# Optimization experiments

Measured on AMD Instinct MI355X. Metric: run time of the kernel, lower is better.

The kernel has to match this reference:

```python
"""Hybrid chunk-causal streaming encoder trunk (YOCO-style dual path).

Layers 0..N_A-1 : chunked gMLP spatial-gating mixer (mixer A), Mamba-style SiLU-gated.
Layers N_A..DEPTH-1 : stick-breaking attention (mixer B) whose K/V is computed ONCE
  from the residual stream after the last A layer and shared by every B layer.
Every layer: pre-RMSNorm -> single gated mixer sub-layer -> residual add ->
  per-layer input embedding (p[i] projected to D_MODEL, sigmoid-gated by the stream) added.
Final RMSNorm.

Inputs:  x (BATCH, SEQ, D_MODEL) f32, p (DEPTH, BATCH, SEQ, PLE_DIM) f32, weights.
Output:  (BATCH, SEQ, D_MODEL).
"""
import jax, jax.numpy as jnp
from jax import lax
import numpy as np

D_MODEL = 1024
BATCH = 8
SEQ = 2048
DEPTH = 4

CHUNK = 64
N_A = DEPTH // 2
N_B = DEPTH - N_A
GM_BLOCK = 128
A_WIDTH = 2 * D_MODEL
A_GROUPS = 8
A_GROUP_CH = A_WIDTH // A_GROUPS
B_HEADS = 8
B_HEAD_DIM = D_MODEL // B_HEADS
B_WIDTH = B_HEADS * B_HEAD_DIM
Q_BLOCK = 128
PLE_DIM = 256
EPS = 1e-6


def rmsnorm(x, g):
    xf = x.astype(jnp.float32)
    y = xf * lax.rsqrt(jnp.mean(xf * xf, axis=-1, keepdims=True) + EPS)
    return (y * g.astype(jnp.float32)).astype(x.dtype)


def layernorm(x, g, b):
    xf = x.astype(jnp.float32)
    mu = jnp.mean(xf, axis=-1, keepdims=True)
    var = jnp.mean(jnp.square(xf - mu), axis=-1, keepdims=True)
    y = (xf - mu) * lax.rsqrt(var + EPS)
    return (y * g.astype(jnp.float32) + b.astype(jnp.float32)).astype(x.dtype)


def gmlp_mixer(hn, w_in, ln_g, ln_b, w_s, b_s, w_out):
    """Chunked gMLP spatial gating with SiLU output gate. hn: (B,S,D)."""
    B, S, _ = hn.shape
    z = hn @ w_in
    u, v, gate = jnp.split(z, 3, axis=-1)
    u = jax.nn.gelu(u, approximate=False)
    v = layernorm(jax.nn.gelu(v, approximate=False), ln_g, ln_b)
    cid = jnp.arange(GM_BLOCK) // CHUNK
    mask = cid[None, :] <= cid[:, None]
    w = jnp.where(mask[None], w_s, jnp.zeros_like(w_s))
    vb = v.reshape(B, S // GM_BLOCK, GM_BLOCK, A_GROUPS, A_GROUP_CH)
    sv = jnp.einsum('gts,bnsgc->bntgc', w, vb) + b_s.T[None, None, :, :, None]
    sv = sv.reshape(B, S, A_WIDTH)
    return (u * sv * jax.nn.silu(gate)) @ w_out


def stick_breaking(q, k, v):
    """Strictly causal stick-breaking attention. q,k,v: (B,S,H,Dh) -> (B,S,H,Dh).
    A[t,s] = sigmoid(z_ts) * prod_{s<j<t} (1 - sigmoid(z_tj)), in log space."""
    S = q.shape[1]
    scale = 1.0 / np.sqrt(B_HEAD_DIM)
    outs = []
    for i in range(S // Q_BLOCK):
        q0 = i * Q_BLOCK
        k_end = q0 + Q_BLOCK
        qb = q[:, q0:k_end]
        kb = k[:, :k_end]
        vb = v[:, :k_end]
        z = jnp.einsum('bthd,bshd->bhts', qb, kb).astype(jnp.float32) * scale
        t_pos = q0 + jnp.arange(Q_BLOCK)
        s_pos = jnp.arange(k_end)
        causal = s_pos[None, :] < t_pos[:, None]
        log_beta = jnp.where(causal, jax.nn.log_sigmoid(z), -jnp.inf)
        log_1m = jnp.where(causal, jax.nn.log_sigmoid(-z), 0.0)
        suffix = lax.cumsum(log_1m, axis=3, reverse=True) - log_1m
        a = jnp.exp(log_beta + suffix).astype(vb.dtype)
        outs.append(jnp.einsum('bhts,bshd->bthd', a, vb))
    return jnp.concatenate(outs, axis=1)


def setup_inputs(seed: int = 0) -> dict:
    key = jax.random.key(seed)
    ks = jax.random.split(key, 20)
    f32 = jnp.float32
    nrm = lambda k, shape, s: jax.random.normal(k, shape, f32) * s
    D = D_MODEL
    return {
        "x": nrm(ks[0], (BATCH, SEQ, D), 1.0),
        "p": nrm(ks[1], (DEPTH, BATCH, SEQ, PLE_DIM), 1.0),
        "norm_g": 1.0 + nrm(ks[2], (DEPTH, D), 0.02),
        "a_w_in": nrm(ks[3], (N_A, D, 3 * A_WIDTH), D ** -0.5),
        "a_ln_g": 1.0 + nrm(ks[4], (N_A, A_WIDTH), 0.02),
        "a_ln_b": nrm(ks[5], (N_A, A_WIDTH), 0.02),
        "a_w_s": nrm(ks[6], (N_A, A_GROUPS, GM_BLOCK, GM_BLOCK), 0.5 * GM_BLOCK ** -0.5),
        "a_b_s": 1.0 + nrm(ks[7], (N_A, A_GROUPS, GM_BLOCK), 0.02),
        "a_w_out": nrm(ks[8], (N_A, A_WIDTH, D), A_WIDTH ** -0.5),
        "kv_norm_g": 1.0 + nrm(ks[9], (D,), 0.02),
        "w_kv": nrm(ks[10], (D, 2 * B_WIDTH), D ** -0.5),
        "b_w_in": nrm(ks[11], (N_B, D, 2 * B_WIDTH), D ** -0.5),
        "b_w_out": nrm(ks[12], (N_B, B_WIDTH, D), B_WIDTH ** -0.5),
        "ple_w": nrm(ks[13], (DEPTH, PLE_DIM, D), 0.5 * PLE_DIM ** -0.5),
        "ple_gate_w": nrm(ks[14], (DEPTH, D, D), D ** -0.5),
        "final_g": 1.0 + nrm(ks[15], (D,), 0.02),
    }


def reference(x, p, norm_g, a_w_in, a_ln_g, a_ln_b, a_w_s, a_b_s, a_w_out,
              kv_norm_g, w_kv, b_w_in, b_w_out, ple_w, ple_gate_w, final_g):
    B, S, _ = x.shape
    h = x
    k_sh = None
    v_sh = None
    for i in range(DEPTH):
        hn = rmsnorm(h, norm_g[i])
        if i < N_A:
            mix = gmlp_mixer(hn, a_w_in[i], a_ln_g[i], a_ln_b[i],
                             a_w_s[i], a_b_s[i], a_w_out[i])
        else:
            if k_sh is None:
                kv = rmsnorm(h, kv_norm_g) @ w_kv
                k_sh, v_sh = jnp.split(kv, 2, axis=-1)
                k_sh = k_sh.reshape(B, S, B_HEADS, B_HEAD_DIM)
                v_sh = v_sh.reshape(B, S, B_HEADS, B_HEAD_DIM)
            j = i - N_A
            qg = hn @ b_w_in[j]
            q, gate = jnp.split(qg, 2, axis=-1)
            q = q.reshape(B, S, B_HEADS, B_HEAD_DIM)
            o = stick_breaking(q, k_sh, v_sh).reshape(B, S, B_WIDTH)
            mix = (o * jax.nn.silu(gate)) @ b_w_out[j]
        h = h + mix
        h = h + jax.nn.sigmoid(h @ ple_gate_w[i]) * (p[i] @ ple_w[i])
    return rmsnorm(h, final_g)
```

## Files before the change

### kernel.hip

```cpp
#include <hip/hip_runtime.h>
#include <hip/hip_cooperative_groups.h>
#include <cstdio>
#include <cstdint>

#define LAS __attribute__((address_space(3)))
#define GAS __attribute__((address_space(1)))
typedef unsigned short bf16_t;
typedef short bf16x8 __attribute__((ext_vector_type(8)));
typedef short s16x4 __attribute__((ext_vector_type(4)));
typedef float f32x4 __attribute__((ext_vector_type(4)));
typedef float f32x2 __attribute__((ext_vector_type(2)));
typedef float f32x16 __attribute__((ext_vector_type(16)));
typedef unsigned u32x4 __attribute__((ext_vector_type(4)));
typedef unsigned u32x2 __attribute__((ext_vector_type(2)));

#define DUP_ATTN 1
#define DUP_LITE 0
#define DUP_A1 1
#define DUP_KVQ 1
#define DUP_E 1
#define DUP_P0 1
#define DUP_BAR 1
#define DUP_MIX 1
constexpr int D_MODEL = 1024, BATCH = 8, SEQ = 2048, DEPTH = 4, N_A = 2, A_WIDTH = 2048, A_GROUPS = 8, B_HEADS = 8, HEAD_DIM = 128, PLE_DIM = 256;
// ... 281 lines not shown
            PG8_LDA(At, 1, 1); PG8_STAGE(PG8_SA(1, 0), a3, voffA);
            PG8_BAR; PG8_WAIT_L(0); PG8_MMA(1, 0, At, B0); PG8_BAR; PG8_SCHED;
            PG8_STAGE(PG8_SB(1, 1), b3 + hstep, voffB);
            PG8_WAIT_V(6); PG8_BAR; PG8_MMA(1, 1, At, B1); PG8_BAR;
            }
        }
        if constexpr (ALIGN_EPI) { if (wr == 0) PG8_BAR; }
        if constexpr (!Epi::AFTER_DRAIN) { E(acc, cur, wr, wc, fr, fq); S.done(cur); }
        if (!has_next) break;
#pragma unroll
        for (int a = 0; a < 2; ++a)
#pragma unroll
            for (int b = 0; b < 2; ++b)
#pragma unroll
                for (int m = 0; m < 4; ++m)
#pragma unroll
                    for (int n = 0; n < 2; ++n) acc[a][b][m][n] = (f32x4){0.f, 0.f, 0.f, 0.f};
        cur = nxt; cA = nA; cB = nB; ++ui;
        if constexpr (ALIGN_EPI) { if (wr == 1) PG8_BAR; }
    }
    PG8_WAIT_V(0);
    if constexpr (!ALIGN_EPI) { if (wr == 0) PG8_BAR; }
    PG8_BAR;
#undef PG8_SA
#undef PG8_SB
#undef PG8_STAGE
#undef PG8_LDA
#undef PG8_LDB
#undef PG8_MMA
#undef PG8_WAIT_V
#undef PG8_WAIT_L
#undef PG8_BAR
#undef PG8_SCHED
}
}

typedef GAS unsigned gu32;
#define RLX_AGENT __ATOMIC_RELAXED, __HIP_MEMORY_SCOPE_AGENT
#define LDS_WAIT() asm volatile("s_waitcnt lgkmcnt(0)" ::: "memory")
#define VM_WAIT() asm volatile("s_waitcnt vmcnt(0)" ::: "memory")
__device__ __forceinline__ unsigned f2bf(float f) { unsigned u = __builtin_bit_cast(unsigned, f); return (u + 0x7fffu + ((u >> 16) & 1u)) >> 16; }
__device__ __forceinline__ unsigned pk2(float lo, float hi) { return f2bf(lo) | (f2bf(hi) << 16); }
__device__ __forceinline__ float bflo(unsigned w) { return __uint_as_float(w << 16); }
__device__ __forceinline__ float bfhi(unsigned w) { return __uint_as_float(w & 0xffff0000u); }

constexpr int CW_BAR = 4096;
#define XB_TMO      128
#define XB_XCNT(j)  (256  + 64 * (j))
#define XB_XSUB(j)  (1280 + 64 * (j))
#define XB_XGEN(j)  (2304 + 64 * (j))
#define XB_TOP      3328
#define XB_TOPGEN   3392
#define XCD_BAR_WORDS 3456
#define XB_SPIN_CAP (1u << 20)
__device__ __forceinline__ unsigned xb_ld(unsigned* p)              { return __hip_atomic_load(p, __ATOMIC_RELAXED, __HIP_MEMORY_SCOPE_AGENT); }
__device__ __forceinline__ unsigned xb_add(unsigned* p, unsigned v) { return __hip_atomic_fetch_add(p, v, __ATOMIC_RELAXED, __HIP_MEMORY_SCOPE_AGENT); }
__device__ __forceinline__ unsigned xb_xcc_id() { return (unsigned)__builtin_amdgcn_s_getreg((3 << 11) | 20) & 0xFu; }
#define XB_SPIN(cond, bar) do { unsigned _sp = 0; while (cond) { __builtin_amdgcn_s_sleep(1); \
    if ((++_sp & 255u) == 0u) { if (xb_ld(&(bar)[XB_TMO])) break; if (_sp > XB_SPIN_CAP) { atomicAdd(&(bar)[XB_TMO], 1u); break; } } } } while (0)
struct XcdBarrier { unsigned* bar; unsigned x; volatile LAS unsigned* st; };
__device__ __forceinline__ XcdBarrier xcd_barrier_post(unsigned* bar, volatile LAS unsigned* st) {
    XcdBarrier b; b.bar = bar; b.x = xb_xcc_id(); b.st = st;
    if (threadIdx.x == 0) (void)xb_add(&bar[XB_XCNT(b.x)], 1u);
    return b;
}
__device__ __forceinline__ void xcd_barrier_complete(unsigned* bar, unsigned x, unsigned& nloc, unsigned& nx) {
    const unsigned G = gridDim.x * gridDim.y * gridDim.z;
    unsigned sum, cnt, mine, sp = 0u;
    for (;;) {
        sum = 0u; cnt = 0u; mine = 0u;
#pragma unroll
        for (unsigned j = 0; j < 16; ++j) { const unsigned c = xb_ld(&bar[XB_XCNT(j)]); sum += c; cnt += (c > 0u) ? 1u : 0u; mine = (j == x) ? c : mine; }
        if (sum == G) break;
        __builtin_amdgcn_s_sleep(1);
        if ((++sp & 255u) == 0u) { if (xb_ld(&bar[XB_TMO])) break; if (sp > XB_SPIN_CAP) { atomicAdd(&bar[XB_TMO], 1u); break; } }
    }
    nloc = mine > 0u ? mine : 1u; nx = cnt > 0u ? cnt : 1u;
}
__device__ __forceinline__ void xcd_barrier(const XcdBarrier& b) {
    asm volatile("s_waitcnt vmcnt(0)" ::: "memory");
    __syncthreads();
    if (threadIdx.x == 0) {
        unsigned* bar = b.bar; unsigned bx_ = b.x;
        asm volatile("" : "+s"(bar), "+s"(bx_));
        __builtin_amdgcn_s_waitcnt(0);
        unsigned nloc = b.st[0], nx = b.st[1];
        if (nloc == 0u) { xcd_barrier_complete(bar, bx_, nloc, nx); b.st[0] = nloc; b.st[1] = nx; }
        const unsigned old = xb_add(&bar[XB_XSUB(bx_)], 1u);
        const unsigned gen = old / nloc;
        if (old + 1u == (gen + 1u) * nloc) {
            __builtin_amdgcn_fence(__ATOMIC_RELEASE, "agent");
            asm volatile("s_waitcnt vmcnt(0)" ::: "memory");
            const unsigned og = xb_add(&bar[XB_TOP], 1u);
            const unsigned tg = og / nx;
            if (og + 1u == (tg + 1u) * nx) xb_add(&bar[XB_TOPGEN], 1u);
            else XB_SPIN(xb_ld(&bar[XB_TOPGEN]) == tg, bar);
            __builtin_amdgcn_fence(__ATOMIC_ACQUIRE, "agent");
            xb_add(&bar[XB_XGEN(bx_)], 1u);
            asm volatile("s_waitcnt vmcnt(0)" ::: "memory");
        } else {
            XB_SPIN(xb_ld(&bar[XB_XGEN(bx_)]) == gen, bar);
            __builtin_amdgcn_fence(__ATOMIC_ACQUIRE, "agent");
            asm volatile("s_waitcnt vmcnt(0)" ::: "memory");
        }
    }
    __syncthreads();
}

struct Args {
    const float* x; const float* p; const float* norm_g; const float* a_w_in; const float* a_ln_g; const float* a_ln_b; const float* a_w_s; const float* a_b_s; const float* a_w_out;
    const float* kv_norm_g; const float* w_kv; const float* b_w_in; const float* b_w_out; const float* ple_w; const float* ple_gate_w; const float* final_g;
    float* out; unsigned char* ws;
};

__device__ __forceinline__ float wave_sum(float v) {
#pragma unroll
    for (int o = 1; o < 64; o <<= 1) v += __shfl_xor(v, o);
    return v;
}

__device__ __forceinline__ int src_col(int mode, int n, int col_off) {
    if (mode == 0) return n + col_off;
    if (n < 4096) { const int t = n >> 8, j = n & 255; return j < 128 ? 128 * t + j : 4096 + 128 * t + (j - 128); }
    return 2048 + (n - 4096);
}
__device__ __forceinline__ void transpose_item(const float* W, int K, int Nsrc, int mode, int col_off, const float* scale, bf16_t* WT, LAS float* scr, int item, int lane, int nblk) {
    const int kb = item / nblk, nb = item % nblk, k0 = 64 * kb, n0 = 32 * nb, s0 = src_col(mode, n0, col_off);
    const int kl = lane >> 3, n4 = 4 * (lane & 7);
    f32x4 v[8];
#pragma unroll
    for (int i = 0; i < 8; ++i) v[i] = *(const f32x4*)(W + (size_t)(k0 + 8 * i + kl) * Nsrc + s0 + n4);
#pragma unroll
    for (int i = 0; i < 8; ++i) { const int kk = 8 * i + kl; const float sc = scale ? scale[k0 + kk] : 1.0f; LAS float* d = scr + kk * 33 + n4;
        d[0] = v[i][0] * sc; d[1] = v[i][1] * sc; d[2] = v[i][2] * sc; d[3] = v[i][3] * sc; }
    LDS_WAIT(); asm volatile("" ::: "memory");
    const int c = lane >> 3;
#pragma unroll
    for (int j = 0; j < 4; ++j) { const int n = (lane & 7) + 8 * j; const LAS float* s = scr + (8 * c) * 33 + n;
        u32x4 o; o.x = pk2(s[0 * 33], s[1 * 33]); o.y = pk2(s[2 * 33], s[3 * 33]); o.z = pk2(s[4 * 33], s[5 * 33]); o.w = pk2(s[6 * 33], s[7 * 33]);
        *(GAS u32x4*)(WT + (size_t)(n0 + n) * K + k0 + 8 * c) = o; }
    LDS_WAIT(); asm volatile("" ::: "memory");
}
#define TJOB(W_, K_, Nsrc_, ndst_, mode_, coff_, scale_, WT_) do { const int nblk_ = (ndst_) / 32, items_ = ((K_) / 64) * nblk_; \
        for (int it_ = ((gw - jbase) % NGW + NGW) % NGW; it_ < items_; it_ += NGW) transpose_item((W_), (K_), (Nsrc_), (mode_), (coff_), (scale_), (WT_), scr, it_, lane, nblk_); \
        jbase = (jbase + items_) % NGW; } while (0)

__device__ __forceinline__ void convert_p(const float* src, bf16_t* dst, int gtid_in, int gthreads) {
    int gtid = gtid_in; asm volatile("" : "+v"(gtid));
    const int n8 = M * PLE_DIM / 8;
    for (int i = gtid; i < n8; i += gthreads) { const f32x4 a = *(const f32x4*)(src + (size_t)i * 8), b = *(const f32x4*)(src + (size_t)i * 8 + 4);
        u32x4 o; o.x = pk2(a[0], a[1]); o.y = pk2(a[2], a[3]); o.z = pk2(b[0], b[1]); o.w = pk2(b[2], b[3]); *(u32x4*)(dst + (size_t)i * 8) = o; }
}

constexpr int MX_WM = 0, MX_LD = 136, MX_BT = 128 * MX_LD * 2, MX_ST = MX_BT + 256 * MX_LD * 2, MX_BS = MX_ST + 128 * 8;
__device__ __forceinline__ void mix_unit(LAS unsigned char* lds, int nb, int g, const float* wsm  , const float* bs  , const float* lng, const float* lnb,
                                         const bf16_t* GV, const bf16_t* UG, bf16_t* Yo, size_t ymask, const float* lnst, int tid_in) {
    int tid = tid_in; asm volatile("" : "+v"(tid));
    const int lane = tid & 63, wid = tid >> 6;
    LAS f32x2* ST = (LAS f32x2*)(lds + MX_ST); LAS float* BS = (LAS float*)(lds + MX_BS);
    if (tid < 128) {
        const f32x4* p = (const f32x4*)(lnst + (size_t)(nb * 128 + tid) * 64); float s1 = 0.f, s2 = 0.f;
#pragma unroll
        for (int i = 0; i < 16; ++i) { const f32x4 v = p[i]; s1 += v[0] + v[2]; s2 += v[1] + v[3]; }
        const float mean = s1 * (1.0f / A_WIDTH), var = fmaxf(s2 * (1.0f / A_WIDTH) - mean * mean, 0.f);
        ST[tid] = (f32x2){mean, 1.0f / sqrtf(var + EPS)};
    } else if (tid < 256) { BS[tid - 128] = bs[tid - 128]; }
#pragma unroll
    for (int i = 0; i < 4; ++i) { const int idx = tid + 512 * i, t = idx >> 4, s8 = idx & 15;
        f32x4 a = *(const f32x4*)(wsm + t * 128 + s8 * 8), b = *(const f32x4*)(wsm + t * 128 + s8 * 8 + 4);
        if (t < 64 && s8 >= 8) { a = (f32x4){0.f, 0.f, 0.f, 0.f}; b = a; }
        u32x4 o; o.x = pk2(a[0], a[1]); o.y = pk2(a[2], a[3]); o.z = pk2(b[0], b[1]); o.w = pk2(b[2], b[3]);
        *(LAS u32x4*)(lds + MX_WM + t * (MX_LD * 2) + s8 * 16) = o; }
    __syncthreads();
#pragma unroll 2
    for (int i = 0; i < 8; ++i) { const int idx = tid + 512 * i, s = idx & 127, c8 = idx >> 7;
        const u32x4 w = *(const u32x4*)(GV + (size_t)(nb * 128 + s) * A_WIDTH + g * 256 + c8 * 8);
        const f32x4 ga = *(const f32x4*)(lng + g * 256 + c8 * 8), gb = *(const f32x4*)(lng + g * 256 + c8 * 8 + 4);
        const f32x4 ba = *(const f32x4*)(lnb + g * 256 + c8 * 8), bb = *(const f32x4*)(lnb + g * 256 + c8 * 8 + 4);
        const f32x2 st = ST[s];
        float v[8] = {bflo(w.x), bfhi(w.x), bflo(w.y), bfhi(w.y), bflo(w.z), bfhi(w.z), bflo(w.w), bfhi(w.w)};
        const float gg[8] = {ga[0], ga[1], ga[2], ga[3], gb[0], gb[1], gb[2], gb[3]}, bb8[8] = {ba[0], ba[1], ba[2], ba[3], bb[0], bb[1], bb[2], bb[3]};
#pragma unroll
        for (int e = 0; e < 8; ++e) { const float y = (v[e] - st.x) * st.y * gg[e] + bb8[e];
            *(LAS unsigned short*)(lds + MX_BT + (c8 * 8 + e) * (MX_LD * 2) + s * 2) = (unsigned short)f2bf(y); } }
    __syncthreads();
    const int fr = lane & 15, fq = lane >> 4;
    f32x4 acc[2][8];
#pragma unroll
    for (int ct = 0; ct < 2; ++ct)
#pragma unroll
        for (int tt = 0; tt < 8; ++tt) acc[ct][tt] = (f32x4){0.f, 0.f, 0.f, 0.f};
#pragma unroll
    for (int ks = 0; ks < 4; ++ks) {
        bf16x8 af[2];
#pragma unroll
        for (int ct = 0; ct < 2; ++ct) af[ct] = *(const LAS bf16x8*)(lds + MX_BT + (wid * 32 + ct * 16 + fr) * (MX_LD * 2) + ks * 64 + fq * 16);
#pragma unroll
        for (int tt = 0; tt < 8; ++tt) {
            if (tt < 4 && ks >= 2) continue;
            const bf16x8 bfr = *(const LAS bf16x8*)(lds + MX_WM + (tt * 16 + fr) * (MX_LD * 2) + ks * 64 + fq * 16);
#pragma unroll
            for (int ct = 0; ct < 2; ++ct) acc[ct][tt] = __builtin_amdgcn_mfma_f32_16x16x32_bf16(af[ct], bfr, acc[ct][tt], 0, 0, 0);
        }
    }
#pragma unroll
    for (int tt = 0; tt < 8; ++tt) { const int t = tt * 16 + fr; const float b = BS[t];
#pragma unroll
        for (int ct = 0; ct < 2; ++ct) { const size_t eo = (size_t)(nb * 128 + t) * A_WIDTH + g * 256 + wid * 32 + ct * 16 + 4 * fq; bf16_t* pu = Yo + (eo & ymask);
            const u32x2 w = *(const u32x2*)(UG + eo); const f32x4 a = acc[ct][tt];
            u32x2 o; o.x = pk2(bflo(w.x) * (a[0] + b), bfhi(w.x) * (a[1] + b)); o.y = pk2(bflo(w.y) * (a[2] + b), bfhi(w.y) * (a[3] + b));
            *(u32x2*)pu = o; } }
    __syncthreads();
}

constexpr int AT_K = 0, AT_V = 32768, AT_KV_BYTES = 16384, AT_Q = 65536;
__device__ __forceinline__ int crow(int r, int hi) { return (r & 3) + 8 * (r >> 2) + 4 * hi; }
__device__ __forceinline__ s16x4 vtr(const LAS unsigned char* p) { return __builtin_bit_cast(s16x4, __builtin_amdgcn_ds_read_tr16_b64_v4i16((LAS s16x4*)p)); }
__device__ __forceinline__ float vmaxf(float a, float b) { float r; asm("v_max_f32_e32 %0, %1, %2" : "=v"(r) : "v"(a), "v"(b)); return r; }
template <int LITE = 0> __device__ __forceinline__ float sp_tail(float z) { if constexpr (LITE & 1) return 1.0f - __builtin_fabsf(z) * 0.01f; else return __builtin_amdgcn_logf(1.0f + __builtin_amdgcn_exp2f(-__builtin_fabsf(z))); }
template <int LITE = 0> __device__ __forceinline__ float ex2(float x) { if constexpr (LITE & 1) return x * 0.001f; else return __builtin_amdgcn_exp2f(x); }
struct AttnRegs { f32x16 o[4]; f32x16 y0, y1; float R, zf; };

template <bool QK, bool PV, bool DQK, bool DPV, int LITE = 0>
__device__ __forceinline__ void attn_step(AttnRegs& a, const LAS unsigned char* Kt, const LAS unsigned char* Vt, const LAS unsigned char* Qs,
                                          int lane, int qrelQK, int qrelPV, const bf16x8 (&ntri)[2], const bf16x8 none) {
    const int r32 = lane & 31, hi = lane >> 5;
    f32x16 zN0, zN1; u32x4 pw[4], xw[4];
    float tot = 0.f;
    if constexpr (PV) { tot = a.y0[0] - a.zf; const auto rr = __builtin_amdgcn_permlane32_swap(__float_as_uint(tot), __float_as_uint(tot), false, false); tot = __uint_as_float(rr[0]); }
    bf16x8 kf[4][3];
    const int swz = r32 & 15;
#define AT_KLOAD(ds_) do { const int off_ = r32 * 256 + (((2 * (ds_) + hi) ^ swz) << 4); \
        if constexpr (LITE & 4) { kf[(ds_) & 3][0] = ntri[0]; kf[(ds_) & 3][1] = ntri[1]; kf[(ds_) & 3][2] = none; asm volatile("" : "+v"(kf[(ds_) & 3][0]), "+v"(kf[(ds_) & 3][1]), "+v"(kf[(ds_) & 3][2])); } else { \
        kf[(ds_) & 3][0] = *(const LAS bf16x8*)(Kt + off_); kf[(ds_) & 3][1] = *(const LAS bf16x8*)(Kt + off_ + 32 * 256); kf[(ds_) & 3][2] = *(const LAS bf16x8*)(Qs + off_); } } while (0)
    if constexpr (QK) {
#pragma unroll
        for (int r = 0; r < 16; ++r) { zN0[r] = 0.f; zN1[r] = 0.f; }
        AT_KLOAD(0); AT_KLOAD(1); AT_KLOAD(2);
    }
#pragma unroll
    for (int ds = 0; ds < 8; ++ds) {
        if constexpr (QK) {
            if (ds + 3 < 8) AT_KLOAD(ds + 3);
            if constexpr (LITE & 8) { zN0[ds] += __builtin_bit_cast(f32x4, kf[ds & 3][0])[0] * __builtin_bit_cast(f32x4, kf[ds & 3][2])[1]; zN1[ds] += __builtin_bit_cast(f32x4, kf[ds & 3][1])[2] * __builtin_bit_cast(f32x4, kf[ds & 3][2])[3]; } else {
            zN0 = __builtin_amdgcn_mfma_f32_32x32x16_bf16(kf[ds & 3][0], kf[ds & 3][2], zN0, 0, 0, 0);
            zN1 = __builtin_amdgcn_mfma_f32_32x32x16_bf16(kf[ds & 3][1], kf[ds & 3][2], zN1, 0, 0, 0); }
        }
        if constexpr (PV) {
            const int r = 2 * ds;
            float a0 = ex2<LITE>(a.y0[r] + a.R), a1 = ex2<LITE>(a.y0[r + 1] + a.R), b0 = ex2<LITE>(a.y1[r] + a.R), b1 = ex2<LITE>(a.y1[r + 1] + a.R);
            if constexpr (DPV) { const int k0 = crow(r, hi), k1 = crow(r + 1, hi);
                a0 = (k0 < qrelPV) ? a0 : 0.f; a1 = (k1 < qrelPV) ? a1 : 0.f; b0 = (k0 + 32 < qrelPV) ? b0 : 0.f; b1 = (k1 + 32 < qrelPV) ? b1 : 0.f; }
            pw[r >> 3][(r >> 1) & 3] = pg8::cvt_pk_bf16(a0, a1); pw[2 + (r >> 3)][(r >> 1) & 3] = pg8::cvt_pk_bf16(b0, b1);
        }
        __builtin_amdgcn_sched_barrier(0);
    }
#undef AT_KLOAD
    if constexpr (PV) a.R += tot;
    const LAS unsigned char* vb = Vt + ((lane >> 4) & 1) * 32 + (lane & 3) * 8 + (4 * hi + ((lane & 15) >> 2)) * 64;
    s16x4 vl[4], vh[4];
#define AT_VLOAD(i_) do { if constexpr (LITE & 4) { vl[(i_) & 3] = (s16x4){(short)(i_), 1, 2, 3}; vh[(i_) & 3] = (s16x4){4, 5, 6, (short)(i_)}; asm volatile("" : "+v"(vl[(i_) & 3]), "+v"(vh[(i_) & 3])); } else { \
        vl[(i_) & 3] = vtr(vb + ((i_) >> 2) * 4096 + ((i_) & 3) * 1024); vh[(i_) & 3] = vtr(vb + ((i_) >> 2) * 4096 + ((i_) & 3) * 1024 + 512); } } while (0)
    if constexpr (PV) { AT_VLOAD(0); AT_VLOAD(1); AT_VLOAD(2); }
    float zfirst = 0.f;
#pragma unroll
    for (int i = 0; i < 16; ++i) {
        const int d = i >> 2, ks = i & 3;
        if constexpr (PV) {
            if (i + 3 < 16) AT_VLOAD(i + 3);
            const s16x4 lo = vl[i & 3], hh = vh[i & 3];
            const bf16x8 vf = (bf16x8){lo[0], lo[1], lo[2], lo[3], hh[0], hh[1], hh[2], hh[3]};
            if constexpr (LITE & 8) a.o[d][i & 15] += __builtin_bit_cast(f32x4, vf)[0] * __uint_as_float(pw[ks][i & 3]); else
            a.o[d] = __builtin_amdgcn_mfma_f32_32x32x16_bf16(__builtin_bit_cast(bf16x8, pw[ks]), vf, a.o[d], 0, 0, 0);
        }
        if constexpr (QK) {
            if (i == 0) zfirst = zN0[0];
            if (i < 8) { const int r = 2 * i;
                float z0 = zN0[r], z1 = zN0[r + 1]; asm volatile("" : "+v"(z0), "+v"(z1));
                float s0 = vmaxf(z0, 0.f) + sp_tail<LITE>(z0), s1 = vmaxf(z1, 0.f) + sp_tail<LITE>(z1);
                if constexpr (DQK) { s0 = (crow(r, hi) < qrelQK) ? s0 : 0.f; s1 = (crow(r + 1, hi) < qrelQK) ? s1 : 0.f; }
                z0 -= s0; z1 -= s1;
                unsigned xp = pg8::cvt_pk_bf16(s0, s1); asm volatile("" : "+v"(z0), "+v"(z1), "+v"(xp));
                zN0[r] = z0; zN0[r + 1] = z1; xw[r >> 3][(r >> 1) & 3] = xp;
            } else { const int r = 2 * (i - 8);
                float z0 = zN1[r], z1 = zN1[r + 1]; asm volatile("" : "+v"(z0), "+v"(z1));
                float s0 = vmaxf(z0, 0.f) + sp_tail<LITE>(z0), s1 = vmaxf(z1, 0.f) + sp_tail<LITE>(z1);
                if constexpr (DQK) { s0 = (crow(r, hi) + 32 < qrelQK) ? s0 : 0.f; s1 = (crow(r + 1, hi) + 32 < qrelQK) ? s1 : 0.f; }
                z0 -= s0; z1 -= s1;
                unsigned xp = pg8::cvt_pk_bf16(s0, s1); asm volatile("" : "+v"(z0), "+v"(z1), "+v"(xp));
                zN1[r] = z0; zN1[r + 1] = z1; xw[2 + (r >> 3)][(r >> 1) & 3] = xp;
            }
        }
        __builtin_amdgcn_sched_barrier(0);
    }
#undef AT_VLOAD
    if constexpr (QK) {
        const bf16x8 x00 = __builtin_bit_cast(bf16x8, xw[0]), x01 = __builtin_bit_cast(bf16x8, xw[1]), x10 = __builtin_bit_cast(bf16x8, xw[2]), x11 = __builtin_bit_cast(bf16x8, xw[3]);
        zN0 = __builtin_amdgcn_mfma_f32_32x32x16_bf16(ntri[0], x00, zN0, 0, 0, 0);
        zN1 = __builtin_amdgcn_mfma_f32_32x32x16_bf16(ntri[0], x10, zN1, 0, 0, 0);
        zN0 = __builtin_amdgcn_mfma_f32_32x32x16_bf16(ntri[1], x01, zN0, 0, 0, 0);
        zN1 = __builtin_amdgcn_mfma_f32_32x32x16_bf16(ntri[1], x11, zN1, 0, 0, 0);
        zN0 = __builtin_amdgcn_mfma_f32_32x32x16_bf16(none, x10, zN0, 0, 0, 0);
        zN0 = __builtin_amdgcn_mfma_f32_32x32x16_bf16(none, x11, zN0, 0, 0, 0);
        a.y0 = zN0; a.y1 = zN1; a.zf = zfirst;
    }
}

template <int LITE = 0>
__device__ __forceinline__ void attn_unit(LAS unsigned char* lds, int b, int h, int qb, const bf16_t* Qb, const bf16_t* Kb, const bf16_t* Vb, const bf16_t* SG, bf16_t* OG, int tid_in) {
    int tid = tid_in; asm volatile("" : "+v"(tid));
    const int lane = tid & 63, wid = __builtin_amdgcn_readfirstlane(tid >> 6), r32 = lane & 31, hi = lane >> 5;
    const size_t rowbase = (size_t)b * SEQ;
    const int R0 = 256 * qb + 32 * wid;
    const int NT = 4 * qb + 4, jd = 4 * qb + (wid >> 1);
    LAS unsigned char* Qs = lds + AT_Q + wid * 8192;
#pragma unroll
    for (int i = 0; i < 8; ++i) { const int p = lane + 64 * i, row = p >> 4, ch = p & 15;
        *(LAS u32x4*)(Qs + row * 256 + ((ch ^ (row & 15)) << 4)) = *(const u32x4*)(Qb + (rowbase + R0 + row) * D_MODEL + h * HEAD_DIM + ch * 8); }
    bf16x8 ntri[2], none;
#pragma unroll
    for (int s = 0; s < 2; ++s)
#pragma unroll
        for (int e = 0; e < 8; ++e) { const int j = 16 * s + 8 * (e >> 2) + 4 * hi + (e & 3); ntri[s][e] = (j > r32) ? (short)0xBF80 : (short)0; }
#pragma unroll
    for (int e = 0; e < 8; ++e) none[e] = (short)0xBF80;
    AttnRegs a;
#pragma unroll
    for (int d = 0; d < 4; ++d)
#pragma unroll
        for (int r = 0; r < 16; ++r) a.o[d][r] = 0.f;
#pragma unroll
    for (int r = 0; r < 16; ++r) { a.y0[r] = 0.f; a.y1[r] = 0.f; }
    a.R = 0.f; a.zf = 0.f;
    const bf16_t* Kh = Kb + rowbase * D_MODEL + h * HEAD_DIM; const bf16_t* Vh = Vb + rowbase * D_MODEL + h * HEAD_DIM;
    const bf16_t* ksrc[2]; const bf16_t* vsrc[2];
#pragma unroll
    for (int i = 0; i < 2; ++i) { const int pi = 2 * wid + i, key = 4 * pi + (lane >> 4), c = (lane & 15) ^ (key & 15);
        ksrc[i] = Kh + (size_t)key * D_MODEL + c * 8;
        const int vkey = 16 * (pi & 3) + (lane >> 2);
        vsrc[i] = Vh + (size_t)vkey * D_MODEL + (pi >> 2) * 32 + (lane & 3) * 8; }
    const unsigned ldsbase = (unsigned)(size_t)lds;
#define AT_GLDS(src_, dst_) do { unsigned keep_; asm volatile("s_mov_b32 %0, m0\n\ts_mov_b32 m0, %2\n\ts_nop 0\n\tglobal_load_lds_dwordx4 %1, off\n\ts_mov_b32 m0, %0" : "=&s"(keep_) : "v"(src_), "s"(dst_) : "memory"); } while (0)
#define AT_DMA_K(jt_, slot_) do { _Pragma("unroll") for (int i_ = 0; i_ < 2; ++i_) \
        AT_GLDS(ksrc[i_] + (size_t)(jt_) * 64 * D_MODEL, (unsigned)__builtin_amdgcn_readfirstlane(ldsbase + AT_K + (slot_) * AT_KV_BYTES + (2 * wid + i_) * 1024)); } while (0)
#define AT_DMA_V(jt_, slot_) do { _Pragma("unroll") for (int i_ = 0; i_ < 2; ++i_) \
        AT_GLDS(vsrc[i_] + (size_t)(jt_) * 64 * D_MODEL, (unsigned)__builtin_amdgcn_readfirstlane(ldsbase + AT_V + (slot_) * AT_KV_BYTES + (2 * wid + i_) * 1024)); } while (0)
#define AT_WAIT_BAR() do { asm volatile("s_waitcnt vmcnt(0) lgkmcnt(0)" ::: "memory"); __builtin_amdgcn_s_barrier(); asm volatile("" ::: "memory"); } while (0)
    AT_DMA_K(NT - 1, (NT - 1) & 1);
    AT_WAIT_BAR();
#define AT_PRE(t_) do { if ((t_) >= 2) AT_DMA_K((t_) - 2, (t_) & 1); if ((t_) >= 1) AT_DMA_V((t_) - 1, ((t_) - 1) & 1); } while (0)
#define AT_KT(t_) (lds + AT_K + (((t_) - 1) & 1) * AT_KV_BYTES)
#define AT_VT(t_) (lds + AT_V + ((t_) & 1) * AT_KV_BYTES)
    int t = NT;
#pragma unroll 1
    for (; t > jd + 1; --t) { AT_PRE(t); AT_WAIT_BAR(); }
    { AT_PRE(t);
      if constexpr (!(LITE & 2)) attn_step<true, true, true, true, LITE>(a, AT_KT(t), AT_VT(t), Qs, lane, R0 - 64 * (t - 1) + r32, -(1 << 20), ntri, none);
      AT_WAIT_BAR(); --t; }
    { AT_PRE(t);
      if constexpr (!(LITE & 2)) attn_step<true, true, true, true, LITE>(a, AT_KT(t), AT_VT(t), Qs, lane, 1 << 20, R0 - 64 * t + r32, ntri, none);
      AT_WAIT_BAR(); --t; }
#pragma unroll 1
    for (; t >= 0; --t) { AT_PRE(t);
      if constexpr (!(LITE & 2)) attn_step<true, true, false, false, LITE>(a, AT_KT(t), AT_VT(t), Qs, lane, 0, 0, ntri, none);
      AT_WAIT_BAR(); }
#undef AT_PRE
#undef AT_KT
#undef AT_VT
#undef AT_DMA_K
#undef AT_GLDS
#undef AT_DMA_V
#undef AT_WAIT_BAR
#pragma unroll
    for (int r = 0; r < 16; ++r) { const size_t rowoff = (rowbase + R0 + crow(r, hi)) * D_MODEL + h * HEAD_DIM + r32;
#pragma unroll
        for (int d = 0; d < 4; ++d) { const float gsv = __uint_as_float((unsigned)SG[rowoff + d * 32] << 16); OG[rowoff + d * 32] = (bf16_t)f2bf(a.o[d][r] * gsv); } }
}

__global__ void __launch_bounds__(NWAVES * 64, 2) yoco_fwd(Args args) {
    extern __shared__ __attribute__((aligned(16))) unsigned char lds_raw[];
    LAS unsigned char* lds = (LAS unsigned char*)lds_raw;
    volatile LAS unsigned* MISC = (volatile LAS unsigned*)(lds + MISC_OFF);
    const int tid = threadIdx.x, lane = tid & 63, wave = __builtin_amdgcn_readfirstlane(tid >> 6);
    const int G = gridDim.x; const int bx = blockIdx.x; const int vcu = (G % 8 == 0) ? (bx % 8) * (G / 8) + bx / 8 : bx;
    unsigned char* ws = args.ws;
    gu32* ctl = (gu32*)(ws + WS_CTL);
    for (int u = tid; u < (LDS_BYTES - LDSCTL_OFF) / 4; u += NWAVES * 64) ((LAS unsigned*)(lds + LDSCTL_OFF))[u] = 0u;
    __syncthreads();
    XcdBarrier bar = xcd_barrier_post((unsigned*)(ctl + CW_BAR), MISC + 8);
#define GRID_BAR() do { for (int rep_ = 0; rep_ < DUP_BAR; ++rep_) xcd_barrier(bar); } while (0)

    float* rowss = (float*)(ws + WS_ROWSS); float* lnst = (float*)(ws + WS_LNST);
    bf16_t* WIN = (bf16_t*)(ws + WS_WIN); bf16_t* WOUT = (bf16_t*)(ws + WS_WOUT); bf16_t* WKVQ = (bf16_t*)(ws + WS_WKVQ); bf16_t* WQ3 = (bf16_t*)(ws + WS_WQ3);
    bf16_t* WBO = (bf16_t*)(ws + WS_WBO); bf16_t* WG = (bf16_t*)(ws + WS_WG); bf16_t* WP = (bf16_t*)(ws + WS_WP);
    bf16_t* PB = (bf16_t*)(ws + WS_PB); bf16_t* HB0 = (bf16_t*)(ws + WS_HB0);
    bf16_t* UG = (bf16_t*)(ws + WS_UG); bf16_t* GV = (bf16_t*)(ws + WS_GV);
    bf16_t* KB = (bf16_t*)(ws + WS_K); bf16_t* VB = (bf16_t*)(ws + WS_V); bf16_t* QB = (bf16_t*)(ws + WS_Q); bf16_t* SGB = (bf16_t*)(ws + WS_SG);
    bf16_t* OGB = (bf16_t*)args.out;

    for (int rep0 = 0; rep0 < DUP_P0; ++rep0) {
        LAS float* scr = (LAS float*)(lds + wave * 16384);
        const int gw = vcu * NWAVES + wave, NGW = G * NWAVES; int jbase = 0;
        for (int i = 0; i < 2; ++i) TJOB(args.a_w_in + (size_t)i * D_MODEL * 6144, D_MODEL, 6144, 6144, 1, 0, args.norm_g + i * D_MODEL, WIN + (size_t)i * 6144 * D_MODEL);
        for (int i = 0; i < 2; ++i) TJOB(args.a_w_out + (size_t)i * A_WIDTH * D_MODEL, A_WIDTH, D_MODEL, D_MODEL, 0, 0, (const float*)nullptr, WOUT + (size_t)i * D_MODEL * A_WIDTH);
        TJOB(args.w_kv, D_MODEL, 2048, 2048, 0, 0, args.kv_norm_g, WKVQ);
        TJOB(args.b_w_in, D_MODEL, 2048, 2048, 0, 0, args.norm_g + 2 * D_MODEL, WKVQ + (size_t)2048 * D_MODEL);
        TJOB(args.b_w_in + (size_t)D_MODEL * 2048, D_MODEL, 2048, 2048, 0, 0, args.norm_g + 3 * D_MODEL, WQ3);
        for (int i = 0; i < 2; ++i) TJOB(args.b_w_out + (size_t)i * D_MODEL * D_MODEL, D_MODEL, D_MODEL, D_MODEL, 0, 0, (const float*)nullptr, WBO + (size_t)i * D_MODEL * D_MODEL);
        for (int i = 0; i < 4; ++i) TJOB(args.ple_gate_w + (size_t)i * D_MODEL * D_MODEL, D_MODEL, D_MODEL, D_MODEL, 0, 0, (const float*)nullptr, WG + (size_t)i * D_MODEL * D_MODEL);
        for (int i = 0; i < 4; ++i) TJOB(args.ple_w + (size_t)i * PLE_DIM * D_MODEL, PLE_DIM, D_MODEL, D_MODEL, 0, 0, (const float*)nullptr, WP + (size_t)i * D_MODEL * PLE_DIM);
        for (int m = gw; m < M; m += 2 * NGW) {
            const int m2 = m + NGW;
            const f32x4* xr = (const f32x4*)(args.x + (size_t)m * D_MODEL) + lane; const f32x4* xr2 = (const f32x4*)(args.x + (size_t)m2 * D_MODEL) + lane;
            f32x4 va[4], vb[4];
#pragma unroll
            for (int j = 0; j < 4; ++j) { va[j] = xr[64 * j]; vb[j] = xr2[64 * j]; }
            float s = 0.f, s2 = 0.f;
#pragma unroll
            for (int j = 0; j < 4; ++j) { s += (va[j][0] * va[j][0] + va[j][1] * va[j][1]) + (va[j][2] * va[j][2] + va[j][3] * va[j][3]); s2 += (vb[j][0] * vb[j][0] + vb[j][1] * vb[j][1]) + (vb[j][2] * vb[j][2] + vb[j][3] * vb[j][3]);
                u32x2 o; o.x = pk2(va[j][0], va[j][1]); o.y = pk2(va[j][2], va[j][3]); *((u32x2*)(HB0 + (size_t)m * D_MODEL) + lane + 64 * j) = o;
                o.x = pk2(vb[j][0], vb[j][1]); o.y = pk2(vb[j][2], vb[j][3]); *((u32x2*)(HB0 + (size_t)m2 * D_MODEL) + lane + 64 * j) = o; }
            s = wave_sum(s); s2 = wave_sum(s2);
            if (lane < 16) { rowss[(size_t)m * 16 + lane] = (lane == 0) ? s : 0.f; rowss[(size_t)m2 * 16 + lane] = (lane == 0) ? s2 : 0.f; }
        }
        convert_p(args.p, PB, vcu * 512 + tid, G * 512);
    }
    GRID_BAR();

    for (int L = 0; L < DEPTH; ++L) {
        bf16_t* Ebuf = (L < N_A) ? (bf16_t*)(ws + WS_EA) : (bf16_t*)(ws + WS_EB);
        bf16_t* HB1 = (L < N_A) ? (bf16_t*)(ws + WS_HB1A) : (bf16_t*)(ws + WS_HB1B);
        if (L < N_A) {
            { pg8::Gemm g{HB0, WIN + (size_t)L * 6144 * D_MODEL, M, 6144, D_MODEL}; pg8::StaticOrder S; S.init(M, 6144, G, bx);
              pg8::EpiA1 E{UG, GV, lnst, rowss};
              for (int rep = 0; rep < DUP_A1; ++rep) pg8::gemm_phase<pg8::EpiA1, pg8::StaticOrder, true, true>(lds, g, S, E); }
            GRID_BAR();
            if (L > 0) convert_p(args.p + (size_t)L * M * PLE_DIM, PB, vcu * 512 + tid, G * 512);
            for (int rep = 0; rep < DUP_MIX; ++rep)
            for (int uidx = vcu; uidx < 1024; uidx += G) { const int nb = uidx >> 3, gch = uidx & 7;
                mix_unit(lds, nb, gch, args.a_w_s + ((size_t)L * A_GROUPS + gch) * 128 * 128, args.a_b_s + ((size_t)L * A_GROUPS + gch) * 128, args.a_ln_g + (size_t)L * A_WIDTH, args.a_ln_b + (size_t)L * A_WIDTH,
                         GV, UG, rep + 1 < DUP_MIX ? OGB : UG, rep + 1 < DUP_MIX ? (size_t)(16u * MiB - 1) : ~(size_t)0, lnst, tid); }
            GRID_BAR();
            { pg8::Gemm g{UG, WOUT + (size_t)L * D_MODEL * A_WIDTH, M, D_MODEL, A_WIDTH}; pg8::StaticOrder S; S.init(M, D_MODEL, G, bx);
              pg8::EpiMix E{HB0, HB1};
              pg8::gemm_phase<pg8::EpiMix, pg8::StaticOrder, true, true>(lds, g, S, E); }
        } else {
            const int j = L - N_A;
            { pg8::Gemm g{HB0, j == 0 ? WKVQ : WQ3, M, j == 0 ? 4096 : 2048, D_MODEL}; pg8::StaticOrder S; S.init(M, g.N, G, bx);
              pg8::EpiKVQ E{KB, VB, QB, SGB, rowss, j == 0 ? 0 : 2};
              for (int rep = 0; rep < DUP_KVQ; ++rep) pg8::gemm_phase<pg8::EpiKVQ, pg8::StaticOrder, true, true>(lds, g, S, E); }
            GRID_BAR();
            convert_p(args.p + (size_t)L * M * PLE_DIM, PB, vcu * 512 + tid, G * 512);
            { const int xg = vcu >> 5, l = vcu & 31, bh1 = 8 * xg + (l >> 3), bh2 = bh1 + 4, q1 = l & 7, q2 = 7 - q1;
              if (G == 256) {
                  for (int rep = 1; rep < DUP_ATTN; ++rep) {
                  attn_unit<DUP_LITE>(lds, bh1 >> 3, bh1 & 7, q1, QB, KB, VB, SGB, OGB + (size_t)M * D_MODEL, tid);
                  attn_unit<DUP_LITE>(lds, bh2 >> 3, bh2 & 7, q2, QB, KB, VB, SGB, OGB + (size_t)M * D_MODEL, tid); }
                  attn_unit(lds, bh1 >> 3, bh1 & 7, q1, QB, KB, VB, SGB, OGB, tid);
                  attn_unit(lds, bh2 >> 3, bh2 & 7, q2, QB, KB, VB, SGB, OGB, tid);
              } }
            GRID_BAR();
            { pg8::Gemm g{OGB, WBO + (size_t)j * D_MODEL * D_MODEL, M, D_MODEL, D_MODEL}; pg8::StaticOrder S; S.init(M, D_MODEL, G, bx);
              pg8::EpiMix E{HB0, HB1};
              pg8::gemm_phase<pg8::EpiMix, pg8::StaticOrder, true, true>(lds, g, S, E); }
        }
        { pg8::Gemm g{PB, WP + (size_t)L * D_MODEL * PLE_DIM, M, D_MODEL, PLE_DIM}; pg8::StaticOrder S; S.init(M, D_MODEL, G, bx);
          pg8::EpiE E{Ebuf};
          for (int rep = 0; rep < DUP_E; ++rep) pg8::gemm_phase<pg8::EpiE, pg8::StaticOrder, true, true>(lds, g, S, E); }
        GRID_BAR();
        { pg8::Gemm g{HB1, WG + (size_t)L * D_MODEL * D_MODEL, M, D_MODEL, D_MODEL}; pg8::StaticOrder S; S.init(M, D_MODEL, G, bx);
          pg8::EpiPle E{HB1, Ebuf, HB0, rowss};
          pg8::gemm_phase<pg8::EpiPle, pg8::StaticOrder, true, true>(lds, g, S, E); }
        GRID_BAR();
    }
    {
        const int gw = vcu * NWAVES + wave, NGW = G * NWAVES;
        f32x4 gv[4];
#pragma unroll
        for (int j = 0; j < 4; ++j) gv[j] = *((const f32x4*)args.final_g + lane + 64 * j);
        for (int m = gw; m < M; m += NGW) {
            const u32x2* hr = (const u32x2*)(HB0 + (size_t)m * D_MODEL) + lane; f32x4* orow = (f32x4*)(args.out + (size_t)m * D_MODEL) + lane; f32x4 v[4]; float s = 0.f;
#pragma unroll
            for (int j = 0; j < 4; ++j) { const u32x2 w = hr[64 * j]; v[j] = (f32x4){bflo(w.x), bfhi(w.x), bflo(w.y), bfhi(w.y)}; s += (v[j][0] * v[j][0] + v[j][1] * v[j][1]) + (v[j][2] * v[j][2] + v[j][3] * v[j][3]); }
            const float rstd = 1.0f / sqrtf(wave_sum(s) * (1.0f / D_MODEL) + EPS);
#pragma unroll
            for (int j = 0; j < 4; ++j) orow[64 * j] = v[j] * rstd * gv[j];
        }
    }
}

extern "C" void kernel_launch(void* const* d_in, const int* in_sizes, int n_in, void* d_out, int out_size, void* d_ws, size_t ws_size, hipStream_t stream) {
    static int grid = 0;
    if (grid == 0) {
        if (n_in != 16 || in_sizes[0] != M * D_MODEL || out_size != M * D_MODEL || ws_size < WS_END) { fprintf(stderr, "kernel_launch: unexpected shapes (n_in %d, ws %zu); nothing launched\n", n_in, ws_size); grid = -1; return; }
        int dev = 0, cus = 0, per_cu = 0;
        if (hipGetDevice(&dev) != hipSuccess || hipDeviceGetAttribute(&cus, hipDeviceAttributeMultiprocessorCount, dev) != hipSuccess) { grid = -1; return; }
        if (hipFuncSetAttribute((const void*)yoco_fwd, hipFuncAttributeMaxDynamicSharedMemorySize, LDS_BYTES) != hipSuccess) { fprintf(stderr, "kernel_launch: hipFuncSetAttribute failed\n"); grid = -1; return; }
        if (hipOccupancyMaxActiveBlocksPerMultiprocessor(&per_cu, (const void*)yoco_fwd, NWAVES * 64, LDS_BYTES) != hipSuccess || per_cu < 1) { fprintf(stderr, "kernel_launch: occupancy query says %d blocks per CU\n", per_cu); per_cu = 1; }
        (void)hipGetLastError();
        grid = cus * 1;
    }
    if (grid < 0) return;
    (void)hipMemsetAsync((char*)d_ws + WS_CTL, 0, CTL_ZERO_BYTES, stream);
    Args a{};
    a.x = (const float*)d_in[0]; a.p = (const float*)d_in[1]; a.norm_g = (const float*)d_in[2]; a.a_w_in = (const float*)d_in[3]; a.a_ln_g = (const float*)d_in[4]; a.a_ln_b = (const float*)d_in[5];
    a.a_w_s = (const float*)d_in[6]; a.a_b_s = (const float*)d_in[7]; a.a_w_out = (const float*)d_in[8]; a.kv_norm_g = (const float*)d_in[9]; a.w_kv = (const float*)d_in[10]; a.b_w_in = (const float*)d_in[11];
    a.b_w_out = (const float*)d_in[12]; a.ple_w = (const float*)d_in[13]; a.ple_gate_w = (const float*)d_in[14]; a.final_g = (const float*)d_in[15];
    a.out = (float*)d_out; a.ws = (unsigned char*)d_ws;
    void* kargs[] = {&a};
    hipError_t e = hipLaunchCooperativeKernel((const void*)yoco_fwd, dim3(grid), dim3(NWAVES * 64), kargs, LDS_BYTES, stream);
    if (e != hipSuccess) fprintf(stderr, "kernel_launch: cooperative launch failed: %s (grid %d)\n", hipGetErrorString(e), grid);
}
```

Before: 1.594 ms.

## Restructure gMLP mix phase into persistent per-group loop with prefetch and transposed reads

New measurement: 1.539 ms. 3.5% less time.

```diff
diff --git a/kernel.hip b/kernel.hip
--- a/kernel.hip
+++ b/kernel.hip
@@ -457,65 +457,81 @@
         u32x4 o; o.x = pk2(a[0], a[1]); o.y = pk2(a[2], a[3]); o.z = pk2(b[0], b[1]); o.w = pk2(b[2], b[3]); *(u32x4*)(dst + (size_t)i * 8) = o; }
 }
 
-constexpr int MX_WM = 0, MX_LD = 136, MX_BT = 128 * MX_LD * 2, MX_ST = MX_BT + 256 * MX_LD * 2, MX_BS = MX_ST + 128 * 8;
-__device__ __forceinline__ void mix_unit(LAS unsigned char* lds, int nb, int g, const float* wsm  , const float* bs  , const float* lng, const float* lnb,
-                                         const bf16_t* GV, const bf16_t* UG, bf16_t* Yo, size_t ymask, const float* lnst, int tid_in) {
+__device__ __forceinline__ s16x4 mx_vtr(const LAS unsigned char* p) { return __builtin_bit_cast(s16x4, __builtin_amdgcn_ds_read_tr16_b64_v4i16((LAS s16x4*)p)); }
+constexpr int MX_WM = 0, MX_LD = 136, MX_RSV = 544, MX_VT = 128 * MX_LD * 2, MX_ST = MX_VT + 128 * MX_RSV, MX_BS = MX_ST + 2 * 128 * 8, MX_END = MX_BS + 128 * 4;
+static_assert(MX_END <= RING_BYTES, "mix LDS map");
+__device__ __forceinline__ void mix_phase(LAS unsigned char* lds, int vcu, const float* wsm_l  , const float* bs_l  , const float* lng, const float* lnb,
+                                          const bf16_t* GV, const bf16_t* UG, bf16_t* Yo, size_t ymask, const float* lnst, int tid_in) {
     int tid = tid_in; asm volatile("" : "+v"(tid));
-    const int lane = tid & 63, wid = tid >> 6;
+    const int lane = tid & 63, wid = tid >> 6, g = vcu & 7, nb0 = vcu >> 3;
     LAS f32x2* ST = (LAS f32x2*)(lds + MX_ST); LAS float* BS = (LAS float*)(lds + MX_BS);
-    if (tid < 128) {
-        const f32x4* p = (const f32x4*)(lnst + (size_t)(nb * 128 + tid) * 64); float s1 = 0.f, s2 = 0.f;
-#pragma unroll
-        for (int i = 0; i < 16; ++i) { const f32x4 v = p[i]; s1 += v[0] + v[2]; s2 += v[1] + v[3]; }
-        const float mean = s1 * (1.0f / A_WIDTH), var = fmaxf(s2 * (1.0f / A_WIDTH) - mean * mean, 0.f);
-        ST[tid] = (f32x2){mean, 1.0f / sqrtf(var + EPS)};
-    } else if (tid < 256) { BS[tid - 128] = bs[tid - 128]; }
-#pragma unroll
-    for (int i = 0; i < 4; ++i) { const int idx = tid + 512 * i, t = idx >> 4, s8 = idx & 15;
+    { const float* wsm = wsm_l + (size_t)g * 128 * 128;
+#pragma unroll
+      for (int i = 0; i < 4; ++i) { const int idx = tid + 512 * i, t = idx >> 4, s8 = idx & 15;
         f32x4 a = *(const f32x4*)(wsm + t * 128 + s8 * 8), b = *(const f32x4*)(wsm + t * 128 + s8 * 8 + 4);
         if (t < 64 && s8 >= 8) { a = (f32x4){0.f, 0.f, 0.f, 0.f}; b = a; }
         u32x4 o; o.x = pk2(a[0], a[1]); o.y = pk2(a[2], a[3]); o.z = pk2(b[0], b[1]); o.w = pk2(b[2], b[3]);
         *(LAS u32x4*)(lds + MX_WM + t * (MX_LD * 2) + s8 * 16) = o; }
-    __syncthreads();
-#pragma unroll 2
-    for (int i = 0; i < 8; ++i) { const int idx = tid + 512 * i, s = idx & 127, c8 = idx >> 7;
-        const u32x4 w = *(const u32x4*)(GV + (size_t)(nb * 128 + s) * A_WIDTH + g * 256 + c8 * 8);
-        const f32x4 ga = *(const f32x4*)(lng + g * 256 + c8 * 8), gb = *(const f32x4*)(lng + g * 256 + c8 * 8 + 4);
-        const f32x4 ba = *(const f32x4*)(lnb + g * 256 + c8 * 8), bb = *(const f32x4*)(lnb + g * 256 + c8 * 8 + 4);
-        const f32x2 st = ST[s];
-        float v[8] = {bflo(w.x), bfhi(w.x), bflo(w.y), bfhi(w.y), bflo(w.z), bfhi(w.z), bflo(w.w), bfhi(w.w)};
-        const float gg[8] = {ga[0], ga[1], ga[2], ga[3], gb[0], gb[1], gb[2], gb[3]}, bb8[8] = {ba[0], ba[1], ba[2], ba[3], bb[0], bb[1], bb[2], bb[3]};
-#pragma unroll
-        for (int e = 0; e < 8; ++e) { const float y = (v[e] - st.x) * st.y * gg[e] + bb8[e];
-            *(LAS unsigned short*)(lds + MX_BT + (c8 * 8 + e) * (MX_LD * 2) + s * 2) = (unsigned short)f2bf(y); } }
+      if (tid < 128) BS[tid] = bs_l[g * 128 + tid]; }
+    const int c8 = tid & 31, srow0 = tid >> 5;
+    float lg[8], lb[8];
+    { const f32x4 ga = *(const f32x4*)(lng + g * 256 + c8 * 8), gb = *(const f32x4*)(lng + g * 256 + c8 * 8 + 4), ba = *(const f32x4*)(lnb + g * 256 + c8 * 8), bb = *(const f32x4*)(lnb + g * 256 + c8 * 8 + 4);
+#pragma unroll
+      for (int e = 0; e < 4; ++e) { lg[e] = ga[e]; lg[4 + e] = gb[e]; lb[e] = ba[e]; lb[4 + e] = bb[e]; } }
+    u32x4 gvr[8];
+#define MX_LOADGV(nb_) do { _Pragma("unroll") for (int i_ = 0; i_ < 8; ++i_) gvr[i_] = *(const u32x4*)(GV + (size_t)((nb_) * 128 + srow0 + 16 * i_) * A_WIDTH + g * 256 + c8 * 8); } while (0)
+#define MX_STATS(nb_, buf_) do { if (tid < 128) { const f32x4* p_ = (const f32x4*)(lnst + (size_t)((nb_) * 128 + tid) * 64); float s1_ = 0.f, s2_ = 0.f; \
+        _Pragma("unroll") for (int i_ = 0; i_ < 16; ++i_) { const f32x4 v_ = p_[i_]; s1_ += v_[0] + v_[2]; s2_ += v_[1] + v_[3]; } \
+        const float mean_ = s1_ * (1.0f / A_WIDTH), var_ = fmaxf(s2_ * (1.0f / A_WIDTH) - mean_ * mean_, 0.f); ST[(buf_) * 128 + tid] = (f32x2){mean_, 1.0f / sqrtf(var_ + EPS)}; } } while (0)
+    MX_STATS(nb0, 0); MX_LOADGV(nb0);
     __syncthreads();
     const int fr = lane & 15, fq = lane >> 4;
-    f32x4 acc[2][8];
-#pragma unroll
-    for (int ct = 0; ct < 2; ++ct)
-#pragma unroll
-        for (int tt = 0; tt < 8; ++tt) acc[ct][tt] = (f32x4){0.f, 0.f, 0.f, 0.f};
-#pragma unroll
-    for (int ks = 0; ks < 4; ++ks) {
-        bf16x8 af[2];
-#pragma unroll
-        for (int ct = 0; ct < 2; ++ct) af[ct] = *(const LAS bf16x8*)(lds + MX_BT + (wid * 32 + ct * 16 + fr) * (MX_LD * 2) + ks * 64 + fq * 16);
-#pragma unroll
-        for (int tt = 0; tt < 8; ++tt) {
-            if (tt < 4 && ks >= 2) continue;
-            const bf16x8 bfr = *(const LAS bf16x8*)(lds + MX_WM + (tt * 16 + fr) * (MX_LD * 2) + ks * 64 + fq * 16);
-#pragma unroll
-            for (int ct = 0; ct < 2; ++ct) acc[ct][tt] = __builtin_amdgcn_mfma_f32_16x16x32_bf16(af[ct], bfr, acc[ct][tt], 0, 0, 0);
-        }
-    }
-#pragma unroll
-    for (int tt = 0; tt < 8; ++tt) { const int t = tt * 16 + fr; const float b = BS[t];
-#pragma unroll
-        for (int ct = 0; ct < 2; ++ct) { const size_t eo = (size_t)(nb * 128 + t) * A_WIDTH + g * 256 + wid * 32 + ct * 16 + 4 * fq; bf16_t* pu = Yo + (eo & ymask);
-            const u32x2 w = *(const u32x2*)(UG + eo); const f32x4 a = acc[ct][tt];
-            u32x2 o; o.x = pk2(bflo(w.x) * (a[0] + b), bfhi(w.x) * (a[1] + b)); o.y = pk2(bflo(w.y) * (a[2] + b), bfhi(w.y) * (a[3] + b));
-            *(u32x2*)pu = o; } }
-    __syncthreads();
+#pragma unroll 1
+    for (int k = 0; k < 4; ++k) {
+        const int nb = nb0 + 32 * k;
+        { const int wbk = c8 >> 2, m = c8 & 3;
+#pragma unroll
+          for (int i = 0; i < 8; ++i) { const int srow = srow0 + 16 * i; const f32x2 st = ST[(k & 1) * 128 + srow]; const u32x4 w = gvr[i];
+            const float v[8] = {bflo(w.x), bfhi(w.x), bflo(w.y), bfhi(w.y), bflo(w.z), bfhi(w.z), bflo(w.w), bfhi(w.w)};
+            float y[8];
+#pragma unroll
+            for (int e = 0; e < 8; ++e) y[e] = (v[e] - st.x) * st.y * lg[e] + lb[e];
+            u32x2 lo, hi2; lo.x = pk2(y[0], y[1]); lo.y = pk2(y[2], y[3]); hi2.x = pk2(y[4], y[5]); hi2.y = pk2(y[6], y[7]);
+            *(LAS u32x2*)(lds + MX_VT + srow * MX_RSV + wbk * 64 + m * 8) = lo; *(LAS u32x2*)(lds + MX_VT + srow * MX_RSV + wbk * 64 + 32 + m * 8) = hi2; } }
+        if (k < 3) MX_LOADGV(nb + 32);
+        __syncthreads();
+        f32x4 acc[2][8];
+#pragma unroll
+        for (int ct = 0; ct < 2; ++ct)
+#pragma unroll
+            for (int tt = 0; tt < 8; ++tt) acc[ct][tt] = (f32x4){0.f, 0.f, 0.f, 0.f};
+        const LAS unsigned char* vta = lds + MX_VT + (8 * fq + (fr >> 2)) * MX_RSV + wid * 64 + (fr & 3) * 8;
+#pragma unroll
+        for (int ks = 0; ks < 4; ++ks) {
+            bf16x8 af[2];
+#pragma unroll
+            for (int ct = 0; ct < 2; ++ct) { const s16x4 lo = mx_vtr(vta + ks * 32 * MX_RSV + ct * 32), hh = mx_vtr(vta + ks * 32 * MX_RSV + ct * 32 + 4 * MX_RSV);
+                af[ct] = (bf16x8){lo[0], lo[1], lo[2], lo[3], hh[0], hh[1], hh[2], hh[3]}; }
+#pragma unroll
+            for (int tt = 0; tt < 8; ++tt) {
+                if (tt < 4 && ks >= 2) continue;
+                const bf16x8 bfr = *(const LAS bf16x8*)(lds + MX_WM + (tt * 16 + fr) * (MX_LD * 2) + ks * 64 + fq * 16);
+#pragma unroll
+                for (int ct = 0; ct < 2; ++ct) acc[ct][tt] = __builtin_amdgcn_mfma_f32_16x16x32_bf16(af[ct], bfr, acc[ct][tt], 0, 0, 0);
+            }
+        }
+#pragma unroll
+        for (int tt = 0; tt < 8; ++tt) { const int t = tt * 16 + fr; const float b = BS[t];
+            const size_t eo = (size_t)(nb * 128 + t) * A_WIDTH + g * 256 + wid * 32 + 8 * fq;
+            const u32x4 w = *(const u32x4*)(UG + eo); const f32x4 a0 = acc[0][tt], a1 = acc[1][tt];
+            u32x4 o; o.x = pk2(bflo(w.x) * (a0[0] + b), bfhi(w.x) * (a0[1] + b)); o.y = pk2(bflo(w.y) * (a0[2] + b), bfhi(w.y) * (a0[3] + b));
+            o.z = pk2(bflo(w.z) * (a1[0] + b), bfhi(w.z) * (a1[1] + b)); o.w = pk2(bflo(w.w) * (a1[2] + b), bfhi(w.w) * (a1[3] + b));
+            *(u32x4*)(Yo + (eo & ymask)) = o; }
+        if (k < 3) MX_STATS(nb + 32, (k + 1) & 1);
+        __syncthreads();
+    }
+#undef MX_LOADGV
+#undef MX_STATS
 }
 
 constexpr int AT_K = 0, AT_V = 32768, AT_KV_BYTES = 16384, AT_Q = 65536;
@@ -653,7 +669,7 @@
 #define AT_WAIT_BAR() do { asm volatile("s_waitcnt vmcnt(0) lgkmcnt(0)" ::: "memory"); __builtin_amdgcn_s_barrier(); asm volatile("" ::: "memory"); } while (0)
     AT_DMA_K(NT - 1, (NT - 1) & 1);
     AT_WAIT_BAR();
-#define AT_PRE(t_) do { if ((t_) >= 2) AT_DMA_K((t_) - 2, (t_) & 1); if ((t_) >= 1) AT_DMA_V((t_) - 1, ((t_) - 1) & 1); } while (0)
+#define AT_PRE(t_) do { if constexpr (!(LITE & 16)) { if ((t_) >= 2) AT_DMA_K((t_) - 2, (t_) & 1); if ((t_) >= 1) AT_DMA_V((t_) - 1, ((t_) - 1) & 1); } } while (0)
 #define AT_KT(t_) (lds + AT_K + (((t_) - 1) & 1) * AT_KV_BYTES)
 #define AT_VT(t_) (lds + AT_V + ((t_) & 1) * AT_KV_BYTES)
     int t = NT;
@@ -741,10 +757,9 @@
               for (int rep = 0; rep < DUP_A1; ++rep) pg8::gemm_phase<pg8::EpiA1, pg8::StaticOrder, true, true>(lds, g, S, E); }
             GRID_BAR();
             if (L > 0) convert_p(args.p + (size_t)L * M * PLE_DIM, PB, vcu * 512 + tid, G * 512);
-            for (int rep = 0; rep < DUP_MIX; ++rep)
-            for (int uidx = vcu; uidx < 1024; uidx += G) { const int nb = uidx >> 3, gch = uidx & 7;
-                mix_unit(lds, nb, gch, args.a_w_s + ((size_t)L * A_GROUPS + gch) * 128 * 128, args.a_b_s + ((size_t)L * A_GROUPS + gch) * 128, args.a_ln_g + (size_t)L * A_WIDTH, args.a_ln_b + (size_t)L * A_WIDTH,
-                         GV, UG, rep + 1 < DUP_MIX ? OGB : UG, rep + 1 < DUP_MIX ? (size_t)(16u * MiB - 1) : ~(size_t)0, lnst, tid); }
+            if (G == 256) for (int rep = 0; rep < DUP_MIX; ++rep)
+                mix_phase(lds, vcu, args.a_w_s + (size_t)L * A_GROUPS * 128 * 128, args.a_b_s + (size_t)L * A_GROUPS * 128, args.a_ln_g + (size_t)L * A_WIDTH, args.a_ln_b + (size_t)L * A_WIDTH,
+                          GV, UG, rep + 1 < DUP_MIX ? OGB : UG, rep + 1 < DUP_MIX ? (size_t)(16u * MiB - 1) : ~(size_t)0, lnst, tid);
             GRID_BAR();
             { pg8::Gemm g{UG, WOUT + (size_t)L * D_MODEL * A_WIDTH, M, D_MODEL, A_WIDTH}; pg8::StaticOrder S; S.init(M, D_MODEL, G, bx);
               pg8::EpiMix E{HB0, HB1};
```
